# Performance work log

Hardware: AMD Instinct MI355X
Metric: run time of the kernel (lower is better)

The kernel has to match this reference:

```python
"""Two-layer YOCO-style hybrid streaming-encoder trunk.

Layer 0 (self part): RMSNorm -> differential attention (two softmax maps per head,
learned lambda, per-head RMS sub-norm) with a shared T5 relative-position bias and a
block-causal chunk mask -> residual; RMSNorm -> squared-ReLU MLP -> residual.
Shared K/V: RMSNorm of the residual stream after the last mixer-A layer (including
its MLP) -> keys, values and per-head forget-gate cumulative log-decay, computed once.
Layer 1 (cross part): RMSNorm -> own query projection -> forgetting attention over the
shared K/V (logit[t,s] += c[t] - c[s], frame-causal s <= t) -> residual; RMSNorm ->
squared-ReLU MLP -> residual. Final RMSNorm.

Input x: (BATCH, SEQ, D_MODEL) float32. Output: (BATCH, SEQ, D_MODEL).
"""
import math
import jax, jax.numpy as jnp
from jax import lax

D_MODEL = 2048
BATCH = 2
SEQ = 16384
DEPTH = 2

CHUNK = 64
Q_BLOCK = 128
N_A_LAYERS = DEPTH // 2
N_B_LAYERS = DEPTH - N_A_LAYERS
HEAD_DIM = 128
DIFF_HEADS = D_MODEL // (2 * HEAD_DIM)
DIFF_VDIM = 2 * HEAD_DIM
FOX_HEADS = D_MODEL // HEAD_DIM
D_FF = 4 * D_MODEL
REL_BUCKETS = 32
REL_MAX_DIST = 128
NORM_EPS = 1e-6
SUBLN_EPS = 1e-5
NEG = -1e30


def rmsnorm(x, g, eps=NORM_EPS):
    xf = x.astype(jnp.float32)
    y = xf * lax.rsqrt(jnp.mean(xf * xf, axis=-1, keepdims=True) + eps)
    return (y * g.astype(jnp.float32)).astype(x.dtype)


def t5_bucket(rel):
    """Bidirectional T5 bucket of rel = key_pos - query_pos (int32)."""
    half = REL_BUCKETS // 2
    max_exact = half // 2
    ret = jnp.where(rel > 0, half, 0)
    n = jnp.abs(rel)
    nf = jnp.maximum(n, 1).astype(jnp.float32)
    large = max_exact + (jnp.log(nf / max_exact) / math.log(REL_MAX_DIST / max_exact)
                         * (half - max_exact)).astype(jnp.int32)
    large = jnp.minimum(large, half - 1)
    return ret + jnp.where(n < max_exact, n, large)


def diff_attention(h, w_qkv, lq1, lk1, lq2, lk2, subln_g, rel_table, lambda_init):
    """Differential attention with T5 bias and block-causal chunk mask.
    h: (B,S,D) normalised input. Returns per-head normalised outputs (B,S,D)."""
    B, S, _ = h.shape
    nb = S // Q_BLOCK
    q, k, v = jnp.split(h @ w_qkv, 3, axis=-1)
    q = q.reshape(B, nb, Q_BLOCK, DIFF_HEADS, 2, HEAD_DIM).transpose(1, 0, 3, 4, 2, 5)
    k = k.reshape(B, S, DIFF_HEADS, 2, HEAD_DIM).transpose(0, 2, 3, 1, 4)
    v = v.reshape(B, S, DIFF_HEADS, DIFF_VDIM).transpose(0, 2, 1, 3)
    f32 = jnp.float32
    lam = (jnp.exp(jnp.sum(lq1.astype(f32) * lk1.astype(f32)))
           - jnp.exp(jnp.sum(lq2.astype(f32) * lk2.astype(f32))) + lambda_init)
    key_pos = jnp.arange(S, dtype=jnp.int32)
    scale = HEAD_DIM ** -0.5

    def block(args):
        qi, bi = args
        q_pos = bi * Q_BLOCK + jnp.arange(Q_BLOCK, dtype=jnp.int32)
        s = jnp.einsum('bhcqd,bhckd->bhcqk', qi, k).astype(f32) * scale
        rel = key_pos[None, :] - q_pos[:, None]
        bias = jnp.transpose(rel_table[t5_bucket(rel)], (2, 0, 1)).astype(f32)
        mask = (key_pos[None, :] // CHUNK) <= (q_pos[:, None] // CHUNK)
        s = jnp.where(mask, s + bias[None, :, None], NEG)
        p = jax.nn.softmax(s, axis=-1)
        a = p[:, :, 0] - lam * p[:, :, 1]
        return jnp.einsum('bhqk,bhkv->bhqv', a.astype(v.dtype), v)

    o = lax.map(block, (q, jnp.arange(nb, dtype=jnp.int32)))
    o = rmsnorm(o, subln_g, SUBLN_EPS) * (1.0 - lambda_init)
    return o.transpose(1, 0, 3, 2, 4).reshape(B, S, D_MODEL)


def shared_kv(h, g, w_k, w_v, w_f, b_f):
    """Shared keys/values/cumulative log-forget from the residual stream."""
    B, S, _ = h.shape
    hn = rmsnorm(h, g)
    k = (hn @ w_k).reshape(B, S, FOX_HEADS, HEAD_DIM).transpose(0, 2, 1, 3)
    v = (hn @ w_v).reshape(B, S, FOX_HEADS, HEAD_DIM).transpose(0, 2, 1, 3)
    log_f = jax.nn.log_sigmoid((hn @ w_f + b_f).astype(jnp.float32))
    c = jnp.cumsum(log_f, axis=1).transpose(0, 2, 1)
    return k, v, c


def forgetting_attention(h, w_q, k, v, c):
    """FoX attention: softmax(q.k/sqrt(d) + c[t] - c[s]) over s <= t."""
    B, S, _ = h.shape
    nb = S // Q_BLOCK
    q = (h @ w_q).reshape(B, nb, Q_BLOCK, FOX_HEADS, HEAD_DIM).transpose(1, 0, 3, 2, 4)
    cq = c.reshape(B, FOX_HEADS, nb, Q_BLOCK).transpose(2, 0, 1, 3)
    key_pos = jnp.arange(S, dtype=jnp.int32)
    scale = HEAD_DIM ** -0.5

    def block(args):
        qi, ci, bi = args
        q_pos = bi * Q_BLOCK + jnp.arange(Q_BLOCK, dtype=jnp.int32)
        s = jnp.einsum('bhqd,bhkd->bhqk', qi, k).astype(jnp.float32) * scale
        mask = key_pos[None, :] <= q_pos[:, None]
        s = jnp.where(mask, s + ci[..., None] - c[:, :, None, :], NEG)
        p = jax.nn.softmax(s, axis=-1)
        return jnp.einsum('bhqk,bhkd->bhqd', p.astype(v.dtype), v)

    o = lax.map(block, (q, cq, jnp.arange(nb, dtype=jnp.int32)))
    return o.transpose(1, 0, 3, 2, 4).reshape(B, S, D_MODEL)


def sq_relu_mlp(h, w_in, w_out):
    return jnp.square(jax.nn.relu(h @ w_in)) @ w_out


def setup_inputs(seed: int = 0) -> dict:
    key = jax.random.key(seed)
    ks = jax.random.split(key, 24)
    D = D_MODEL
    nrm = jax.random.normal
    f32 = jnp.float32
    return {
        "x": nrm(ks[0], (BATCH, SEQ, D), f32),
        "rel_bias_table": 0.5 * nrm(ks[1], (REL_BUCKETS, DIFF_HEADS), f32),
        "attn_norm_g": 1.0 + 0.02 * nrm(ks[2], (DEPTH, D), f32),
        "mlp_norm_g": 1.0 + 0.02 * nrm(ks[3], (DEPTH, D), f32),
        "w_qkv_a": nrm(ks[4], (N_A_LAYERS, D, 3 * D), f32) * D ** -0.5,
        "lam_q1": 0.1 * nrm(ks[5], (N_A_LAYERS, HEAD_DIM), f32),
        "lam_k1": 0.1 * nrm(ks[6], (N_A_LAYERS, HEAD_DIM), f32),
        "lam_q2": 0.1 * nrm(ks[7], (N_A_LAYERS, HEAD_DIM), f32),
        "lam_k2": 0.1 * nrm(ks[8], (N_A_LAYERS, HEAD_DIM), f32),
        "subln_g": 1.0 + 0.02 * nrm(ks[9], (N_A_LAYERS, DIFF_VDIM), f32),
        "w_o_a": nrm(ks[10], (N_A_LAYERS, D, D), f32) * D ** -0.5,
        "kv_norm_g": 1.0 + 0.02 * nrm(ks[11], (D,), f32),
        "w_k_b": nrm(ks[12], (D, D), f32) * D ** -0.5,
        "w_v_b": nrm(ks[13], (D, D), f32) * D ** -0.5,
        "w_f_b": nrm(ks[14], (D, FOX_HEADS), f32) * D ** -0.5,
        "b_f_b": 2.0 + 0.1 * nrm(ks[15], (FOX_HEADS,), f32),
        "w_q_b": nrm(ks[16], (N_B_LAYERS, D, D), f32) * D ** -0.5,
        "w_o_b": nrm(ks[17], (N_B_LAYERS, D, D), f32) * D ** -0.5,
        "w_mlp_in": nrm(ks[18], (DEPTH, D, D_FF), f32) * D ** -0.5,
        "w_mlp_out": nrm(ks[19], (DEPTH, D_FF, D), f32) * D_FF ** -0.5,
        "final_norm_g": 1.0 + 0.02 * nrm(ks[20], (D,), f32),
    }


def reference(x, rel_bias_table, attn_norm_g, mlp_norm_g, w_qkv_a, lam_q1, lam_k1,
              lam_q2, lam_k2, subln_g, w_o_a, kv_norm_g, w_k_b, w_v_b, w_f_b, b_f_b,
              w_q_b, w_o_b, w_mlp_in, w_mlp_out, final_norm_g):
    h = x
    k_sh = v_sh = c_sh = None
    for layer in range(DEPTH):
        hn = rmsnorm(h, attn_norm_g[layer])
        if layer < N_A_LAYERS:
            i = layer
            lambda_init = 0.8 - 0.6 * math.exp(-0.3 * layer)
            o = diff_attention(hn, w_qkv_a[i], lam_q1[i], lam_k1[i], lam_q2[i], lam_k2[i],
                               subln_g[i], rel_bias_table, lambda_init)
            h = h + o @ w_o_a[i]
        else:
            j = layer - N_A_LAYERS
            if j == 0:
                k_sh, v_sh, c_sh = shared_kv(h, kv_norm_g, w_k_b, w_v_b, w_f_b, b_f_b)
            o = forgetting_attention(hn, w_q_b[j], k_sh, v_sh, c_sh)
            h = h + o @ w_o_b[j]
        hn = rmsnorm(h, mlp_norm_g[layer])
        h = h + sq_relu_mlp(hn, w_mlp_in[layer], w_mlp_out[layer])
    return rmsnorm(h, final_norm_g)
```

## Files before the change

### kernel.hip

```cpp
#include <hip/hip_runtime.h>
#include <hip/hip_cooperative_groups.h>
#include <cstdio>
#include <cstdint>
namespace cg = cooperative_groups;
namespace pg8 {
#define PG8_LAS __attribute__((address_space(3)))
typedef unsigned short bf16_t;
typedef short bf16x8 __attribute__((ext_vector_type(8)));
typedef float f32x4 __attribute__((ext_vector_type(4)));
typedef unsigned u32x4 __attribute__((ext_vector_type(4)));
constexpr int BM = 256, BK = 64, HALF = 128, HTB = HALF * BK * 2  , STAGE_BYTES = 8 * HTB, NXCD = 8, WGM = 8;

__host__ __device__ __forceinline__ int lds_byte(int r, int c) { const int st = (r >> 4) * 2 + (c >> 5), rr = r & 15, cc = c & 31, ob = rr * 64 + cc * 2; return st * 1024 + (ob ^ (((ob >> 9) & 1) << 5)); }
__host__ __device__ __forceinline__ void stage_rc(int b, int& R, int& C) { const int st = b / 1024, sb = b % 1024, swz = sb ^ (((sb >> 9) & 1) << 5); R = (st >> 1) * 16 + swz / 64; C = (st & 1) * 32 + (swz % 64) / 2; }
__host__ __device__ __forceinline__ int perm32(int rho) { const int n = rho >> 4, i = rho & 15; return 8 * (i >> 2) + 4 * n + (i & 3); }

struct Unit { int pm, pn; };
struct Gemm { const bf16_t* A; const bf16_t* Bt; int M, N, K; };

struct StaticOrder {
    int nM, nN, nwg, G, c;
    __host__ __device__ void init(int M, int N, int G_, int c_) { nM = M / BM; nN = N / BM; nwg = nM * nN; G = G_; c = c_; }
    __host__ __device__ bool next(int i, Unit& u) const {
        const long L = (long)i * G + c; if (L >= nwg) return false;
// ... 162 lines not shown
#ifndef PG8_ALIGN
#define PG8_ALIGN true
#endif
namespace att {
typedef unsigned short bf16;
typedef short bf16x8 __attribute__((ext_vector_type(8)));
typedef short s16x4 __attribute__((ext_vector_type(4)));
typedef float f32x16 __attribute__((ext_vector_type(16)));
typedef float f32x4 __attribute__((ext_vector_type(4)));
typedef unsigned u32x4 __attribute__((ext_vector_type(4)));
constexpr int D = 128, NW = 8, QBLK = 32, KVBLK = 64, QB = NW * QBLK, LDQ = 6144, LDO = 2048;
constexpr float SCALE = 0.08838834764831845f, THR = 8.f;
constexpr int SHM_V = KVBLK * D * 2, SHM_K = KVBLK * D * 2, NSLOT = 3;
constexpr int OFF_V = 0, OFF_K = NSLOT * SHM_V, OFF_WS = OFF_K + NSLOT * SHM_K, OFF_CL = OFF_WS + NW * 64 * 4, OFF_TB = OFF_CL + NSLOT * 256, LDS_BYTES = OFF_TB + 8192;
#define KSWZ(row, colB) ((row) * 256 + ((colB) ^ (((row) & 7) << 4)))
#define SBAR() __builtin_amdgcn_sched_barrier(0)
__device__ __forceinline__ int v_st(int k, int c) { const int kk = (k & ~0xC) | ((k & 4) << 1) | ((k & 8) >> 1); return ((kk >> 3) * 4 + (c >> 5)) * 512 + ((kk & 7) * 32 + (c & 31)) * 2; }
__device__ __forceinline__ int v_rd_base(int lane) { return ((lane & 3) << 3) | (((lane >> 2) & 3) << 6) | (((lane >> 4) & 1) << 5) | (((lane >> 5) & 1) << 8); }
constexpr int v_rd_off(int d0, int ks, int half) { return d0 * 512 + ks * 4096 + half * 2048; }
__device__ __forceinline__ int crow(int r, int hi) { return (r & 3) + 8 * (r >> 2) + 4 * hi; }
__device__ __forceinline__ unsigned cvtpk(float lo, float hi) { unsigned r; asm volatile("v_cvt_pk_bf16_f32 %0, %1, %2" : "=v"(r) : "v"(lo), "v"(hi)); return r; }
__device__ __forceinline__ void mask_tile(f32x16& p0, f32x16& p1, int dq, unsigned W) {
    const float NEG = -__builtin_inff();
#pragma unroll
    for (int r = 0; r < 16; ++r) { const int c = (r & 3) + 8 * (r >> 2);
        if ((unsigned)(dq - c) >= W) p0[r] = NEG;
        if ((unsigned)(dq - c - 32) >= W) p1[r] = NEG; }
}
__device__ __forceinline__ void add_bias(f32x16& p0, f32x16& p1, const float* tb, int relbase) {
    const float* t = tb + relbase;
#pragma unroll
    for (int r = 0; r < 16; ++r) { const int c = (r & 3) + 8 * (r >> 2); p0[r] += t[c]; p1[r] += t[c + 32]; }
}
__device__ __forceinline__ void partialSM(f32x16& p0, f32x16& p1, float& m_reg, float& mn, float& alpha) {
    float pmax = p0[0]; for (int r = 1; r < 16; ++r) pmax = fmaxf(pmax, p0[r]); for (int r = 0; r < 16; ++r) pmax = fmaxf(pmax, p1[r]);
    { auto rr = __builtin_amdgcn_permlane32_swap(__float_as_uint(pmax), __float_as_uint(pmax), false, false);
      pmax = fmaxf(__uint_as_float(rr[0]), __uint_as_float(rr[1])); }
    constexpr float C2 = 1.4426950408889634f * SCALE;
    if (__builtin_expect(__all((pmax - m_reg) * SCALE <= THR), 1)) { mn = m_reg; alpha = 1.f; }
    else { mn = fmaxf(m_reg, pmax); alpha = __builtin_amdgcn_exp2f((m_reg - mn) * C2); m_reg = mn; }
    const float mnL = -mn * C2;
    for (int r = 0; r < 16; ++r) p0[r] = fmaf(p0[r], C2, mnL); for (int r = 0; r < 16; ++r) p1[r] = fmaf(p1[r], C2, mnL);
    for (int r = 0; r < 16; ++r) p0[r] = __builtin_amdgcn_exp2f(p0[r]);
}
__device__ __forceinline__ void finishSM(f32x16& p0, f32x16& p1, float alpha, float& l_reg, bf16x8& pa0, bf16x8& pa1, bf16x8& pa2, bf16x8& pa3) {
    for (int r = 0; r < 16; ++r) p1[r] = __builtin_amdgcn_exp2f(p1[r]);
    float ps = 0; for (int r = 0; r < 16; ++r) ps += p0[r]; for (int r = 0; r < 16; ++r) ps += p1[r];
    { auto rr = __builtin_amdgcn_permlane32_swap(__float_as_uint(ps), __float_as_uint(ps), false, false);
      ps = __uint_as_float(rr[0]) + __uint_as_float(rr[1]); }
    l_reg = l_reg * alpha + ps;
#define PK4(P, B_, OUT) do { unsigned a0 = cvtpk(P[B_+0], P[B_+1]), a1 = cvtpk(P[B_+2], P[B_+3]);                          \
        unsigned b0 = cvtpk(P[B_+4], P[B_+5]), b1 = cvtpk(P[B_+6], P[B_+7]);                                             \
        auto r0 = __builtin_amdgcn_permlane32_swap(a0, b0, false, false); auto r1 = __builtin_amdgcn_permlane32_swap(a1, b1, false, false); \
        u32x4 w = {r0[0], r1[0], r0[1], r1[1]}; OUT = *reinterpret_cast<bf16x8*>(&w); } while (0)
    PK4(p0, 0, pa0); PK4(p0, 8, pa1); PK4(p1, 0, pa2); PK4(p1, 8, pa3);
#undef PK4
}
template <bool SK, int MODE>
__device__ __forceinline__ void qkt(f32x16& p0, f32x16& p1, const char* lds, int kslot  , int cslot  , int r32, int hi, const bf16x8* qr, bool act) {
    if (SK && !act) { const float NEG = -__builtin_inff();
#pragma unroll
        for (int r = 0; r < 16; ++r) { p0[r] = NEG; p1[r] = NEG; } return; }
    if (MODE == 1) { const float* cl = (const float*)(lds + OFF_CL) + cslot + 4 * hi;
#pragma unroll
        for (int g = 0; g < 4; ++g) { const f32x4 a = *(const f32x4*)(cl + 8 * g), b = *(const f32x4*)(cl + 32 + 8 * g);
            p0[4 * g] = a[0]; p0[4 * g + 1] = a[1]; p0[4 * g + 2] = a[2]; p0[4 * g + 3] = a[3];
            p1[4 * g] = b[0]; p1[4 * g + 1] = b[1]; p1[4 * g + 2] = b[2]; p1[4 * g + 3] = b[3]; } }
    else { p0 = f32x16{}; p1 = f32x16{}; }
    const char* K_lds = lds + OFF_K + kslot;
    const char* kb[4];
#pragma unroll
    for (int dd = 0; dd < 4; ++dd) kb[dd] = K_lds + KSWZ(r32, (dd * 16 + hi * 8) * 2);
#pragma unroll
    for (int d0 = 0; d0 < 8; ++d0) { const char* a = kb[d0 & 3] + (d0 >> 2) * 128;
        bf16x8 b0 = *reinterpret_cast<const bf16x8*>(a);
        bf16x8 b1 = *reinterpret_cast<const bf16x8*>(a + 32 * 256);
        p0 = __builtin_amdgcn_mfma_f32_32x32x16_bf16(b0, qr[d0], p0, 0, 0, 0);
        p1 = __builtin_amdgcn_mfma_f32_32x32x16_bf16(b1, qr[d0], p1, 0, 0, 0); }
}
template <bool SK>
__device__ __forceinline__ void pv_tile(f32x16* o, int vb0  , bf16x8 pa0, bf16x8 pa1, bf16x8 pa2, bf16x8 pa3, bool act) {
    if (SK && !act) return;
#define TRRD(dst, off) asm volatile("ds_read_b64_tr_b16 %0, %1 offset:%2" : "=&v"(dst) : "v"(vb0), "i"(off) : "memory")
#define PV_D0(d0) do { s16x4 l0, l1, l2, l3, h0, h1, h2, h3; constexpr int b_ = v_rd_off(d0, 0, 0); \
        TRRD(l0, b_); TRRD(h0, b_ + 2048); TRRD(l1, b_ + 4096); TRRD(h1, b_ + 6144); TRRD(l2, b_ + 8192); TRRD(h2, b_ + 10240); TRRD(l3, b_ + 12288); TRRD(h3, b_ + 14336); \
        asm volatile("s_waitcnt lgkmcnt(0)" ::: "memory"); SBAR(); \
        o[d0] = __builtin_amdgcn_mfma_f32_32x32x16_bf16(pa0, (bf16x8){l0[0], l0[1], l0[2], l0[3], h0[0], h0[1], h0[2], h0[3]}, o[d0], 0, 0, 0);   \
        o[d0] = __builtin_amdgcn_mfma_f32_32x32x16_bf16(pa1, (bf16x8){l1[0], l1[1], l1[2], l1[3], h1[0], h1[1], h1[2], h1[3]}, o[d0], 0, 0, 0);   \
        o[d0] = __builtin_amdgcn_mfma_f32_32x32x16_bf16(pa2, (bf16x8){l2[0], l2[1], l2[2], l2[3], h2[0], h2[1], h2[2], h2[3]}, o[d0], 0, 0, 0);   \
        o[d0] = __builtin_amdgcn_mfma_f32_32x32x16_bf16(pa3, (bf16x8){l3[0], l3[1], l3[2], l3[3], h3[0], h3[1], h3[2], h3[3]}, o[d0], 0, 0, 0); } while (0)
    PV_D0(0); PV_D0(1); PV_D0(2); PV_D0(3);
#undef PV_D0
#undef TRRD
}
struct BlockRef { const bf16* Q; const bf16* K; const bf16* V; bf16* O; const float* CB; int P0, jlo, h; };
__device__ __forceinline__ void glds16(const void* sbase, unsigned voff, unsigned lds_dst) { unsigned keep;
    asm volatile("s_mov_b32 %0, m0\n\ts_mov_b32 m0, %3\n\ts_nop 0\n\tglobal_load_lds_dwordx4 %1, %2\n\ts_mov_b32 m0, %0" : "=&s"(keep) : "v"(voff), "s"(sbase), "s"(lds_dst) : "memory"); }
__device__ __forceinline__ void glds4(const void* sbase, unsigned voff, unsigned lds_dst) { unsigned keep;
    asm volatile("s_mov_b32 %0, m0\n\ts_mov_b32 m0, %3\n\ts_nop 0\n\tglobal_load_lds_dword %1, %2\n\ts_mov_b32 m0, %0" : "=&s"(keep) : "v"(voff), "s"(sbase), "s"(lds_dst) : "memory"); }
#define WAIT_BAR(N) asm volatile("s_waitcnt vmcnt(" #N ") lgkmcnt(0)\n\ts_barrier" ::: "memory")
#define LD8(p) (*reinterpret_cast<const bf16x8*>(p))
template <int MODE>
__device__ __forceinline__ void attn_block(const BlockRef& cur, char* lds) {
    constexpr bool SK = (MODE == 0);
    constexpr int NDMA = (MODE == 1) ? 5 : 4;
    int tid = threadIdx.x; asm volatile("" : "+v"(tid));
    const int wid = __builtin_amdgcn_readfirstlane(tid >> 6), lane = tid & 63, r32 = lane & 31, hi = lane >> 5;
    const int j_lo = cur.jlo, NT = cur.P0 / KVBLK + QB / KVBLK - j_lo;
    const int qlo = cur.P0 + wid * QBLK, qm = qlo + r32 - 4 * hi;
    float* ws = (float*)(lds + OFF_WS) + wid * 64; float* li_l = ws, * al_l = ws + 32;
    const float* tbh = (const float*)(lds + OFF_TB) + cur.h * 256;
    float m_reg = -1e30f, l_reg = 0; f32x16 o[4] = {};
    const unsigned lds0 = (unsigned)(uintptr_t)lds;
    const int vb0 = (int)lds0 + OFF_V + v_rd_base(lane);
    unsigned koff0, koff1, voff0, voff1;
    { const int pc = wid * 2; int row = pc * 4 + (lane >> 4), c = (lane & 15) ^ (row & 7); koff0 = (unsigned)((row * LDQ + c * 8) * 2);
      row += 4; c = (lane & 15) ^ (row & 7); koff1 = (unsigned)((row * LDQ + c * 8) * 2);
      int st = 2 * pc + (lane >> 5), kk = ((st >> 2) << 3) | ((lane & 31) >> 2), k = (kk & ~0xC) | ((kk & 4) << 1) | ((kk & 8) >> 1); voff0 = (unsigned)((k * LDQ + (st & 3) * 32 + (lane & 3) * 8) * 2);
      st += 2; kk = ((st >> 2) << 3) | ((lane & 31) >> 2); k = (kk & ~0xC) | ((kk & 4) << 1) | ((kk & 8) >> 1); voff1 = (unsigned)((k * LDQ + (st & 3) * 32 + (lane & 3) * 8) * 2); }
    const unsigned kdst = lds0 + OFF_K + wid * 2048, vdst = lds0 + OFF_V + wid * 2048, cdst = lds0 + OFF_CL, lane4 = (unsigned)lane * 4u;
#define TILEB(t) ((size_t)(j_lo + (t)) * (KVBLK * LDQ * 2))
#define DMA_K(t, slot) do { const char* g_ = (const char*)cur.K + TILEB(t); glds16(g_, koff0, kdst + (slot)); glds16(g_, koff1, kdst + (slot) + 1024); \
                            if (MODE == 1) glds4(cur.CB + (size_t)(j_lo + (t)) * KVBLK, lane4, cdst + ((slot) >> 6)); } while (0)
#define DMA_V(t, slot) do { const char* g_ = (const char*)cur.V + TILEB(t); glds16(g_, voff0, vdst + (slot)); glds16(g_, voff1, vdst + (slot) + 1024); } while (0)
#define RESC(a) do { if (__any((a) < 1.f)) { if (hi == 0) al_l[r32] = (a); asm volatile("s_waitcnt lgkmcnt(0)" ::: "memory");              \
                     for (int d_ = 0; d_ < 4; ++d_) for (int r = 0; r < 16; ++r) o[d_][r] *= al_l[crow(r, hi)]; } } while (0)
#define KBASE(t) ((j_lo + (t)) * KVBLK)
#define ACT(t) (MODE == 0 ? (KBASE(t) <= qlo) : true)
#define MASKT(P0_, P1_, t) do { const int kb_ = KBASE(t);                                                                              \
        if (MODE == 1) { if (kb_ + KVBLK - 1 > qlo) mask_tile(P0_, P1_, qm - kb_, 0x40000000u); }                                       \
        else { if (kb_ <= qlo && kb_ + KVBLK - 1 - qlo >= -90) add_bias(P0_, P1_, tbh, kb_ - qm + 192); } } while (0)
    DMA_K(0, 0); DMA_V(0, 0); DMA_K(1, SHM_K);
    bf16x8 qr[8];
    { const unsigned qo = (unsigned)(((wid * QBLK + r32) * LDQ + hi * 8) * 2);
#pragma unroll
      for (int d0 = 0; d0 < 8; ++d0) qr[d0] = LD8((const char*)cur.Q + qo + d0 * 32); }
    WAIT_BAR(0);
    int sl_prev = 2 * SHM_K, sl_cur = 0, sl_nxt = SHM_K;
#define ROT() do { const int t_ = sl_prev; sl_prev = sl_cur; sl_cur = sl_nxt; sl_nxt = t_; } while (0)
    f32x16 pA0, pA1, pB0, pB1; float mnA, mnB, alA, alB; bf16x8 pa0, pa1, pa2, pa3;
    DMA_K(2, sl_prev); DMA_V(1, sl_nxt);
    SBAR(); qkt<SK, MODE>(pA0, pA1, lds, sl_cur, sl_cur >> 8, r32, hi, qr, ACT(0));
    MASKT(pA0, pA1, 0); partialSM(pA0, pA1, m_reg, mnA, alA);
    if (2 < NT) { if (MODE == 1) WAIT_BAR(5); else WAIT_BAR(4); } else WAIT_BAR(0);
    ROT();
#define STEP(PL, PX0, PX1, mnX, alX, PY0, PY1, alY, s) do {                                                                    \
        if ((PL) || (s) + 2 < NT) DMA_K((s) + 2, sl_prev);                                                                     \
        if ((PL) || (s) + 1 < NT) DMA_V((s) + 1, sl_nxt);                                                                      \
        SBAR(); qkt<(SK && !(PL)), MODE>(PX0, PX1, lds, sl_cur, sl_cur >> 8, r32, hi, qr, ACT(s));                             \
        finishSM(PY0, PY1, alY, l_reg, pa0, pa1, pa2, pa3); SBAR();                                                            \
        pv_tile<(SK && !(PL))>(o, vb0 + sl_prev, pa0, pa1, pa2, pa3, ACT((s) - 1)); if (!(PL)) MASKT(PX0, PX1, (s)); partialSM(PX0, PX1, m_reg, mnX, alX); \
        RESC(alX);                                                                                                             \
        if ((PL) || (s) + 2 < NT) { if (MODE == 1) WAIT_BAR(5); else WAIT_BAR(4); } else WAIT_BAR(0);                          \
        ROT(); } while (0)
    int s = 1;
    { const int NH = NT - (MODE == 0 ? 6 : 4) - 2;
      for (; s + 1 < NH; s += 2) {
        STEP(true, pB0, pB1, mnB, alB, pA0, pA1, alA, s);
        STEP(true, pA0, pA1, mnA, alA, pB0, pB1, alB, s + 1);
      } }
    for (; s + 1 < NT; s += 2) {
        STEP(false, pB0, pB1, mnB, alB, pA0, pA1, alA, s);
        STEP(false, pA0, pA1, mnA, alA, pB0, pB1, alB, s + 1);
    }
    if (s < NT) {
        STEP(false, pB0, pB1, mnB, alB, pA0, pA1, alA, s);
        finishSM(pB0, pB1, alB, l_reg, pa0, pa1, pa2, pa3); SBAR(); pv_tile<SK>(o, vb0 + sl_prev, pa0, pa1, pa2, pa3, ACT(NT - 1));
    } else {
        finishSM(pA0, pA1, alA, l_reg, pa0, pa1, pa2, pa3); SBAR(); pv_tile<SK>(o, vb0 + sl_prev, pa0, pa1, pa2, pa3, ACT(NT - 1));
    }
    if (hi == 0) li_l[r32] = l_reg; asm volatile("s_waitcnt lgkmcnt(0)" ::: "memory");
    float rli[16];
#pragma unroll
    for (int r = 0; r < 16; ++r) rli[r] = __builtin_amdgcn_rcpf(li_l[crow(r, hi)]);
    char* Ow = (char*)cur.O; const unsigned oo = (unsigned)(((wid * QBLK + 4 * hi) * LDO + r32) * 2);
#pragma unroll
    for (int r = 0; r < 16; ++r) { const unsigned orow = (unsigned)(((r & 3) + 8 * (r >> 2)) * LDO * 2);
#pragma unroll
        for (int d0 = 0; d0 < 4; ++d0) { const float v = o[d0][r] * rli[r];
            const float vn = __shfl_xor(v, 1);
            if ((r32 & 1) == 0) *(unsigned*)(Ow + (oo + orow + d0 * 64)) = cvtpk(v, vn); } }
    asm volatile("s_waitcnt lgkmcnt(0)\n\ts_barrier" ::: "memory");
#undef TILEB
#undef DMA_K
#undef DMA_V
#undef RESC
#undef KBASE
#undef ACT
#undef MASKT
#undef ROT
#undef STEP
}
#undef WAIT_BAR
#undef LD8
#undef SBAR
#undef KSWZ
}
#define GAS __attribute__((address_space(1)))
#define LAS __attribute__((address_space(3)))
typedef unsigned short bf16;
typedef unsigned v4u __attribute__((ext_vector_type(4)));
typedef unsigned v2u __attribute__((ext_vector_type(2)));
typedef float f32x4 __attribute__((ext_vector_type(4)));
constexpr int NWAVES = 8;
constexpr int BATCH = 2, SEQ = 16384, DM = 2048, TOK = BATCH * SEQ, FF = 8192, NQKV = 6144, NQKV1 = 6400, FH = 16;
constexpr float NORM_EPS = 1e-6f, SUBLN_EPS = 1e-5f, LAMBDA_INIT = 0.2f;
constexpr size_t MiB = 1u << 20;
constexpr size_t WS_F = 0, WS_CB = 2 * MiB;
constexpr size_t WS_WQKV0 = 4 * MiB, WS_WOA = 28 * MiB, WS_WMI0 = 36 * MiB, WS_WMO0 = 68 * MiB, WS_WQKV1 = 100 * MiB, WS_WOB = 126 * MiB, WS_WMI1 = 134 * MiB, WS_WMO1 = 166 * MiB;
constexpr size_t WS_NRM = 198 * MiB;
constexpr size_t WS_RS = 198 * MiB + 65536;
constexpr size_t WS_BAR = 199 * MiB;
constexpr size_t WS_HB = 712 * MiB;
constexpr size_t WS_QKV = 200 * MiB;
constexpr size_t WS_OC = 584 * MiB;
constexpr size_t WS_HID = 200 * MiB;
constexpr size_t WS_XN = 840 * MiB;
constexpr size_t WS_END = 968 * MiB;
constexpr int LDS_BYTES = 147456;

__device__ __forceinline__ unsigned char* launder_p(unsigned char* p) { asm volatile("" : "+s"(p)); return p; }
__device__ __forceinline__ unsigned f2bf(float f) { unsigned u = __builtin_bit_cast(unsigned, f); return (u + 0x7fffu + ((u >> 16) & 1u)) >> 16; }
__device__ __forceinline__ unsigned pk2(float lo, float hi) { return f2bf(lo) | (f2bf(hi) << 16); }
__device__ __forceinline__ float bf2f(unsigned short b) { return __builtin_bit_cast(float, (unsigned)b << 16); }
__device__ __forceinline__ float wave_sum(float v) {
#pragma unroll
    for (int o = 1; o < 64; o <<= 1) v += __shfl_xor(v, o);
    return v;
}
__device__ __forceinline__ void transpose_item(const float* W, int K, int N, bf16* WT, int row_off, const float* g, LAS float* scr, int item, int lane) {
    const int nblk = N / 32, kb = item / nblk, nb = item % nblk, k0 = 64 * kb, n0 = 32 * nb;
#pragma unroll 8
    for (int i = 0; i < 32; ++i) { const int kk = 2 * i + (lane >> 5); float v = W[(size_t)(k0 + kk) * N + n0 + (lane & 31)]; if (g) v *= g[k0 + kk]; scr[kk * 33 + (lane & 31)] = v; }
    asm volatile("s_waitcnt lgkmcnt(0)" ::: "memory");
    const int c = lane & 7;
#pragma unroll
    for (int j = 0; j < 4; ++j) { const int n = (lane >> 3) + 8 * j; const LAS float* s = scr + (8 * c) * 33 + n;
        v4u o; o.x = pk2(s[0 * 33], s[1 * 33]); o.y = pk2(s[2 * 33], s[3 * 33]); o.z = pk2(s[4 * 33], s[5 * 33]); o.w = pk2(s[6 * 33], s[7 * 33]);
        *(v4u*)(WT + (size_t)(row_off + n0 + n) * K + k0 + 8 * c) = o; }
    asm volatile("s_waitcnt lgkmcnt(0)" ::: "memory");
}
__device__ __forceinline__ void norm_row_to_bf16(const float* xrow, bf16* orow, int lane) {
    const f32x4* xr = (const f32x4*)xrow + lane;
    f32x4 v[8]; float s = 0.f;
#pragma unroll
    for (int j = 0; j < 8; ++j) { v[j] = xr[64 * j]; s += (v[j].x * v[j].x + v[j].y * v[j].y) + (v[j].z * v[j].z + v[j].w * v[j].w); }
    const float rstd = 1.f / sqrtf(wave_sum(s) * (1.f / DM) + NORM_EPS);
    v2u* o8 = (v2u*)orow + lane;
#pragma unroll
    for (int j = 0; j < 8; ++j) { v2u w; w.x = pk2(v[j].x * rstd, v[j].y * rstd); w.y = pk2(v[j].z * rstd, v[j].w * rstd); o8[64 * j] = w; }
}
__device__ __forceinline__ void norm_phase(const float* src, bf16* dst, int gw, int NGW, int lane) {
    for (int m = gw; m < TOK; m += NGW) norm_row_to_bf16(src + (size_t)m * DM, dst + (size_t)m * DM, lane);
}
__device__ __forceinline__ void final_norm_phase(float* io, const float* g, const float* rs, int gw, int NGW, int lane) {
    for (int m = gw; m < TOK; m += NGW) {
        f32x4* xr = (f32x4*)(io + (size_t)m * DM) + lane; const f32x4* gr = (const f32x4*)g + lane;
        const float rstd = 1.f / sqrtf(rs[m] * (1.f / DM) + NORM_EPS);
#pragma unroll
        for (int j = 0; j < 8; ++j) xr[64 * j] = xr[64 * j] * rstd * gr[64 * j];
    }
}
__device__ __forceinline__ void combine_phase(const bf16* OC, bf16* O, const float* lq1, const float* lk1, const float* lq2, const float* lk2, const float* sg, int gw, int NGW, int lane) {
    const float s1 = wave_sum(lq1[lane] * lk1[lane] + lq1[lane + 64] * lk1[lane + 64]), s2 = wave_sum(lq2[lane] * lk2[lane] + lq2[lane + 64] * lk2[lane + 64]);
    const float lam = expf(s1) - expf(s2) + LAMBDA_INIT;
    float gs[8];
#pragma unroll
    for (int e = 0; e < 8; ++e) gs[e] = sg[(lane & 31) * 8 + e] * (1.f - LAMBDA_INIT);
    for (int m = gw; m < TOK; m += NGW) {
        const v4u* a = (const v4u*)(OC + (size_t)m * DM) + lane; const v4u* b = (const v4u*)(OC + (size_t)TOK * DM + (size_t)m * DM) + lane; v4u* o = (v4u*)(O + (size_t)m * DM) + lane;
#pragma unroll
        for (int st = 0; st < 4; ++st) { const v4u av = a[64 * st], bv = b[64 * st]; float d[8]; float ss = 0.f;
#pragma unroll
            for (int e = 0; e < 4; ++e) { const unsigned aw = av[e], bw = bv[e];
                d[2 * e] = __builtin_bit_cast(float, aw << 16) - lam * __builtin_bit_cast(float, bw << 16);
                d[2 * e + 1] = __builtin_bit_cast(float, aw & 0xffff0000u) - lam * __builtin_bit_cast(float, bw & 0xffff0000u);
                ss += d[2 * e] * d[2 * e] + d[2 * e + 1] * d[2 * e + 1]; }
#pragma unroll
            for (int of = 1; of < 32; of <<= 1) ss += __shfl_xor(ss, of);
            const float rstd = 1.f / sqrtf(ss * (1.f / 256.f) + SUBLN_EPS);
            v4u w; w.x = pk2(d[0] * rstd * gs[0], d[1] * rstd * gs[1]); w.y = pk2(d[2] * rstd * gs[2], d[3] * rstd * gs[3]);
            w.z = pk2(d[4] * rstd * gs[4], d[5] * rstd * gs[5]); w.w = pk2(d[6] * rstd * gs[6], d[7] * rstd * gs[7]); o[64 * st] = w; }
    }
}
__device__ __forceinline__ void cumsum_phase(const float* F, const float* bfb, float* CB, LAS unsigned char* lds, int bx, int G, int tid) {
    LAS double* sc = (LAS double*)lds;
    for (int bh = bx; bh < BATCH * FH; bh += G) {
        const int b = bh / FH, h = bh % FH; const float bias = bfb[h];
        const float* fp = F + ((size_t)b * SEQ + (size_t)tid * 32) * FH + h;
        float ls[32]; double run = 0.0;
#pragma unroll
        for (int i = 0; i < 32; ++i) { const float x = fp[(size_t)i * FH] + bias; ls[i] = fminf(x, 0.f) - log1pf(expf(-fabsf(x))); run += (double)ls[i]; }
        sc[tid] = run; __syncthreads();
        int cur = 0;
        for (int of = 1; of < 512; of <<= 1) { double v = sc[cur * 512 + tid]; if (tid >= of) v += sc[cur * 512 + tid - of]; sc[(cur ^ 1) * 512 + tid] = v; cur ^= 1; __syncthreads(); }
        double acc = sc[cur * 512 + tid] - run;
        float* op = CB + (size_t)bh * SEQ + (size_t)tid * 32;
#pragma unroll
        for (int i = 0; i < 32; ++i) { acc += (double)ls[i]; op[i] = (float)(-acc * 11.313708498984761); }
        __syncthreads();
    }
}

__device__ __forceinline__ void rownorm_phase(const bf16* QKV, unsigned* NRM, int bx, int G, int tid) {
    for (int vw = bx; vw < 256; vw += G) {
        const int bh = vw >> 3, part = vw & 7, b = bh >> 4, h = bh & 15;
        const char* base = (const char*)(QKV + ((size_t)b * SEQ + (size_t)part * 2048) * NQKV + h * 128);
        const unsigned vo = (unsigned)(((tid >> 4) * NQKV + (tid & 15) * 8) * 2);
        float mq = 0.f, mk = 0.f;
#pragma unroll 4
        for (int it = 0; it < 64; ++it) {
            const char* rp = base + (size_t)it * 32 * NQKV * 2;
            const v4u qv = *(const v4u*)(rp + vo), kv = *(const v4u*)(rp + vo + 2048 * 2);
            float sq = 0.f, sk = 0.f;
#pragma unroll
            for (int e = 0; e < 4; ++e) { const float a0 = __builtin_bit_cast(float, qv[e] << 16), a1 = __builtin_bit_cast(float, qv[e] & 0xffff0000u), b0 = __builtin_bit_cast(float, kv[e] << 16), b1 = __builtin_bit_cast(float, kv[e] & 0xffff0000u);
                sq += a0 * a0 + a1 * a1; sk += b0 * b0 + b1 * b1; }
#pragma unroll
            for (int of = 1; of < 16; of <<= 1) { sq += __shfl_xor(sq, of); sk += __shfl_xor(sk, of); }
            mq = fmaxf(mq, sq); mk = fmaxf(mk, sk);
        }
// ... 64 lines not shown
        } else {
            XB_SPIN(xb_ld(&bar[XB_XGEN(b.x)]) == gen, bar);
            __builtin_amdgcn_fence(__ATOMIC_ACQUIRE, "agent");
            asm volatile("s_waitcnt vmcnt(0)" ::: "memory");
        }
    }
    __syncthreads();
}

struct Args { const float* in[21]; float* out; unsigned char* ws; };
template <int MODE> __device__ __forceinline__ bool attn_item(int i, int G, int bx, int& s, int& x) {
    constexpr int NS = MODE == 0 ? 64 : 32;
    if ((G & 7) == 0) { const int xcd = bx & 7, k = bx >> 3, kpx = G >> 3; const int idx = k + i * kpx; if (idx >= (NS / 8) * 32) return false; s = (idx >> 5) * 8 + xcd; x = idx & 31; return true; }
    const int L = bx + i * G; if (L >= NS * 32) return false; s = L >> 5; x = L & 31; return true;
}
template <int MODE> __device__ __forceinline__ att::BlockRef attn_ref(int s, int qb, int jlo, const bf16* QKV, bf16* Obuf, const float* CB) {
    att::BlockRef r; r.P0 = qb * 256; r.jlo = jlo;
    if (MODE == 0) { const int xcd = s & 7, sl = s >> 3, vh = sl & 1, c = (sl >> 1) & 1, bh = xcd * 2 + ((sl >> 2) & 1), b = bh >> 3, h = bh & 7;
        const bf16* base = QKV + (size_t)b * SEQ * NQKV;
        r.Q = base + (size_t)r.P0 * NQKV + h * 256 + c * 128; r.K = base + 2048 + h * 256 + c * 128; r.V = base + 4096 + h * 256 + vh * 128;
        r.O = Obuf + (size_t)c * TOK * DM + ((size_t)b * SEQ + r.P0) * DM + h * 256 + vh * 128; r.CB = nullptr; r.h = h; }
    else { const int b = s >> 4, h = s & 15; const bf16* base = QKV + (size_t)b * SEQ * NQKV;
        r.Q = base + (size_t)r.P0 * NQKV + h * 128; r.K = base + 2048 + h * 128; r.V = base + 4096 + h * 128;
        r.O = Obuf + ((size_t)b * SEQ + r.P0) * DM + h * 128; r.CB = CB + (size_t)s * SEQ; r.h = 0; }
    return r;
}
template <int MODE> __device__ __forceinline__ void attn_phase(char* lds, const bf16* QKV, bf16* Obuf, const float* CB, const unsigned* NRM, int G, int bx) {
    int* jt = (int*)(lds + att::OFF_TB);
    if (MODE == 1) {
        int tid = threadIdx.x; asm volatile("" : "+v"(tid)); const int w = __builtin_amdgcn_readfirstlane(tid >> 6), lane = tid & 63;
        if (tid < 64) jt[tid] = 0;
        __syncthreads();
        for (int e = w; e < 64; e += 8) { int s, x; if (!attn_item<MODE>(e >> 1, G, bx, s, x)) break;
            const int qb = (e & 1) ? 63 - x : x, jmax = qb * 4; const float* cb = CB + (size_t)s * SEQ;
            const float qn = sqrtf(__uint_as_float(NRM[s * 2])) * 1.01f, kn = sqrtf(__uint_as_float(NRM[s * 2 + 1])) * 1.01f;
            const float thr = cb[qb * 256] - 110.f * 11.313708498984761f - 2.f * qn * kn;
            int need = 0;
            for (int j0 = jmax - 1; j0 >= 0; j0 -= 64) { const int j = j0 - lane; const bool c = (j >= 0) && (cb[(j >= 0 ? j : 0) * 64 + 63] >= thr);
                const unsigned long long m = __ballot(c); const int n = __builtin_popcountll(m); need += n; if (n < 64) break; }
            if (lane == 0) jt[e] = jmax - need; }
        __syncthreads();
    }
    for (int i = 0; ; ++i) { int s, x; if (!attn_item<MODE>(i, G, bx, s, x)) break;
        for (int pass = 0; pass < 2; ++pass) {
            const int jl = (MODE == 1 && i < 32) ? jt[i * 2 + pass] : 0;
            const att::BlockRef cur = attn_ref<MODE>(s, pass ? 63 - x : x, jl, QKV, Obuf, CB);
            att::attn_block<MODE>(cur, lds); } }
}

__global__ void __launch_bounds__(NWAVES * 64, 2) yoco_fwd(Args args) {
    extern __shared__ __attribute__((aligned(16))) unsigned char lds[];
    cg::grid_group grid = cg::this_grid();
    LAS unsigned char* ldsl = (LAS unsigned char*)lds;
    const int G = gridDim.x, bx = blockIdx.x, NGW = G * NWAVES;
    int tid, lane, wave, gw;
#define FRESH() do { tid = threadIdx.x; asm volatile("" : "+v"(tid)); lane = tid & 63; wave = __builtin_amdgcn_readfirstlane(tid >> 6); gw = bx * NWAVES + wave; } while (0)
    FRESH();
#define WSP(T, off) ((T*)(launder_p(args.ws) + (off)))
#define Wqkv0 WSP(bf16, WS_WQKV0)
#define Woa WSP(bf16, WS_WOA)
#define Wmi0 WSP(bf16, WS_WMI0)
#define Wmo0 WSP(bf16, WS_WMO0)
#define Wqkv1 WSP(bf16, WS_WQKV1)
#define Wob WSP(bf16, WS_WOB)
#define Wmi1 WSP(bf16, WS_WMI1)
#define Wmo1 WSP(bf16, WS_WMO1)
#define QKV WSP(bf16, WS_QKV)
#define OC WSP(bf16, WS_OC)
#define HID WSP(bf16, WS_HID)
#define XN WSP(bf16, WS_XN)
#define Fb WSP(float, WS_F)
#define CB WSP(float, WS_CB)
#define NRM WSP(unsigned, WS_NRM)
#define RS WSP(float, WS_RS)
#define HB WSP(bf16, WS_HB)
#define out ((float*)launder_p((unsigned char*)args.out))
#define XIN ((const float*)launder_p((unsigned char*)args.in[0]))
    volatile LAS unsigned* xst = (volatile LAS unsigned*)(ldsl + LDS_BYTES - 64);
    if (tid < 2) xst[tid] = 0u;
    __syncthreads();
    const XcdBarrier xbar = xcd_barrier_post(WSP(unsigned, WS_BAR), xst);

    {
        LAS float* scr = (LAS float*)(ldsl + wave * 16384);
        bf16* const wqkv1 = Wqkv1;
        const float* ag = args.in[2]; const float* mg = args.in[3]; const float* kg = args.in[11];
        constexpr int I_QKV = (DM / 64) * (NQKV / 32), I_DD = (DM / 64) * (DM / 32), I_MI = (DM / 64) * (FF / 32), I_MO = (FF / 64) * (DM / 32);
        constexpr int NITEMS = I_QKV + 5 * I_DD + 2 * I_MI + 2 * I_MO;
        for (int it = gw; it < NITEMS; it += NGW) {
            int r = it;
            if (r < I_QKV) { transpose_item(args.in[4], DM, NQKV, Wqkv0, 0, ag, scr, r, lane); continue; } r -= I_QKV;
            if (r < I_DD) { transpose_item(args.in[10], DM, DM, Woa, 0, nullptr, scr, r, lane); continue; } r -= I_DD;
            if (r < I_DD) { transpose_item(args.in[16], DM, DM, wqkv1, 0, ag + DM, scr, r, lane); continue; } r -= I_DD;
            if (r < I_DD) { transpose_item(args.in[12], DM, DM, wqkv1, DM, kg, scr, r, lane); continue; } r -= I_DD;
            if (r < I_DD) { transpose_item(args.in[13], DM, DM, wqkv1, 2 * DM, kg, scr, r, lane); continue; } r -= I_DD;
            if (r < I_DD) { transpose_item(args.in[17], DM, DM, Wob, 0, nullptr, scr, r, lane); continue; } r -= I_DD;
            if (r < I_MI) { transpose_item(args.in[18], DM, FF, Wmi0, 0, mg, scr, r, lane); continue; } r -= I_MI;
            if (r < I_MI) { transpose_item(args.in[18] + (size_t)DM * FF, DM, FF, Wmi1, 0, mg + DM, scr, r, lane); continue; } r -= I_MI;
            if (r < I_MO) { transpose_item(args.in[19], FF, DM, Wmo0, 0, nullptr, scr, r, lane); continue; } r -= I_MO;
            transpose_item(args.in[19] + (size_t)FF * DM, FF, DM, Wmo1, 0, nullptr, scr, r, lane);
        }
        { const float* wf = args.in[14]; const int gt = bx * 512 + tid, NT_ = G * 512;
          for (int e = gt; e < (NQKV1 - NQKV) * DM; e += NT_) { const int n = e / DM, k = e % DM; wqkv1[(size_t)(NQKV + n) * DM + k] = (n < FH) ? (bf16)f2bf(wf[(size_t)k * FH + n] * kg[k]) : (bf16)0; } }
        if (bx == 0 && tid < 64) NRM[tid] = 0u;
        { float* rsz = RS; for (int e = bx * 512 + tid; e < 4 * TOK; e += G * 512) rsz[e] = 0.f; }
        norm_phase(XIN, XN, gw, NGW, lane);
    }
    grid.sync();
#define GSYNC() xcd_barrier(xbar)
#define GEMM_PHASE(EPI, A_, B_, N_, K_, ...) do { pg8::Gemm g{A_, B_, TOK, N_, K_}; pg8::StaticOrder S; S.init(TOK, N_, G, bx); EPI E{__VA_ARGS__}; \
        pg8::gemm_phase<EPI, pg8::StaticOrder, PG8_ALIGN, PG8_SP2>(ldsl, g, S, E); } while (0)
    typedef pg8::EpiX<0, false, false, false> EpiQKV0; typedef pg8::EpiX<3, true, false, false> EpiQKV1; typedef pg8::EpiX<1, true, false, false> EpiMlpIn;
    typedef pg8::EpiX<2, false, true, true> EpiRes; typedef pg8::EpiX<2, false, false, true> EpiResLast;
    GEMM_PHASE(EpiQKV0, XN, Wqkv0, NQKV, DM, QKV, NQKV, nullptr, nullptr, nullptr, nullptr, nullptr);
    GSYNC();
    {
      FRESH(); const float* tab = args.in[1]; float* tb = (float*)(lds + att::OFF_TB);
      for (int idx = tid; idx < 2048; idx += 512) { const int h = idx >> 8, rel = (idx & 255) - 192; const int n = rel < 0 ? -rel : rel;
          int bk = n < 8 ? n : 8 + (n >= 12) + (n >= 16) + (n >= 23) + (n >= 32) + (n >= 46) + (n >= 64) + (n >= 91); if (rel > 0) bk += 16;
          tb[idx] = (tab[bk * 8 + h] - tab[15 * 8 + h]) * 11.313708498984761f; }
      __syncthreads();
      attn_phase<0>((char*)lds, QKV, OC, nullptr, nullptr, G, bx);
    }
    GSYNC();
    FRESH(); combine_phase(OC, XN, args.in[5], args.in[6], args.in[7], args.in[8], args.in[9], gw, NGW, lane);
    GSYNC();
    GEMM_PHASE(EpiRes, XN, Woa, DM, DM, HB, DM, XIN, out, nullptr, nullptr, RS);
    GSYNC();
    GEMM_PHASE(EpiMlpIn, HB, Wmi0, FF, DM, HID, FF, nullptr, nullptr, nullptr, RS, nullptr);
    GSYNC();
    GEMM_PHASE(EpiRes, HID, Wmo0, DM, FF, XN, DM, out, out, nullptr, nullptr, RS + TOK);
    GSYNC();
    GEMM_PHASE(EpiQKV1, XN, Wqkv1, NQKV1, DM, QKV, NQKV, nullptr, nullptr, Fb, RS + TOK, nullptr);
    GSYNC();
    FRESH(); cumsum_phase(Fb, args.in[15], CB, ldsl, bx, G, tid);
    rownorm_phase(QKV, NRM, bx, G, tid);
    GSYNC();
    attn_phase<1>((char*)lds, QKV, XN, CB, NRM, G, bx);
    GSYNC();
    GEMM_PHASE(EpiRes, XN, Wob, DM, DM, HB, DM, out, out, nullptr, nullptr, RS + 2 * TOK);
    GSYNC();
    GEMM_PHASE(EpiMlpIn, HB, Wmi1, FF, DM, HID, FF, nullptr, nullptr, nullptr, RS + 2 * TOK, nullptr);
    GSYNC();
    GEMM_PHASE(EpiResLast, HID, Wmo1, DM, FF, nullptr, DM, out, out, nullptr, nullptr, RS + 3 * TOK);
    GSYNC();
    FRESH(); final_norm_phase(out, args.in[20], RS + 3 * TOK, gw, NGW, lane);
}

#undef out
#undef XIN
extern "C" void kernel_launch(void* const* d_in, const int* in_sizes, int n_in, void* d_out, int out_size, void* d_ws, size_t ws_size, hipStream_t stream) {
    static int grid = 0;
    if (grid == 0) {
        if (n_in != 21 || in_sizes[0] != TOK * DM || out_size != TOK * DM || ws_size < WS_END) { fprintf(stderr, "kernel_launch: unexpected shapes (n_in %d, in0 %d, out %d, ws %zu)\n", n_in, n_in > 0 ? in_sizes[0] : -1, out_size, ws_size); grid = -1; return; }
        int dev = 0, cus = 0, per_cu = 0;
        (void)hipGetDevice(&dev); (void)hipDeviceGetAttribute(&cus, hipDeviceAttributeMultiprocessorCount, dev);
        if (hipFuncSetAttribute((const void*)yoco_fwd, hipFuncAttributeMaxDynamicSharedMemorySize, LDS_BYTES) != hipSuccess) { fprintf(stderr, "kernel_launch: hipFuncSetAttribute failed\n"); grid = -1; return; }
        if (hipOccupancyMaxActiveBlocksPerMultiprocessor(&per_cu, (const void*)yoco_fwd, NWAVES * 64, LDS_BYTES) != hipSuccess || per_cu < 1) { fprintf(stderr, "kernel_launch: occupancy query gives %d\n", per_cu); per_cu = 1; }
        (void)hipGetLastError();
        grid = cus > 0 ? cus : 256;
    }
    if (grid < 0) return;
    if (hipMemsetAsync((char*)d_ws + WS_BAR, 0, 16384, stream) != hipSuccess) { fprintf(stderr, "kernel_launch: hipMemsetAsync failed\n"); return; }
    Args a{};
    for (int i = 0; i < 21; ++i) a.in[i] = (const float*)d_in[i];
    a.out = (float*)d_out; a.ws = (unsigned char*)d_ws;
    void* kargs[] = {&a};
    hipError_t e = hipLaunchCooperativeKernel((const void*)yoco_fwd, dim3(grid), dim3(NWAVES * 64), kargs, LDS_BYTES, stream);
    if (e != hipSuccess) fprintf(stderr, "kernel_launch: cooperative launch failed: %s (grid %d)\n", hipGetErrorString(e), grid);
}
// ... 1 lines not shown
```

Baseline: 11.69 ms.

## Double-buffer PV transposed LDS reads and widen weight transpose tiles to 64x64

The PV tile now issues the transposed LDS reads for the next head-dim slice before running the MFMAs on the current one. It alternates two register sets and waits with a partial lgkmcnt, so LDS latency overlaps matrix work instead of a full wait per slice. Separately, the weight-transpose prologue processes 64x64 tiles with 16-byte vector global loads and a 65-stride LDS scratch, replacing 64x32 tiles with scalar loads. The per-wave scratch stride grows to fit the larger tile. The cost is more VGPR pressure in the attention loop and more LDS per wave in the prologue.

```diff
diff --git a/kernel.hip b/kernel.hip
--- a/kernel.hip
+++ b/kernel.hip
@@ -268,15 +268,29 @@
 __device__ __forceinline__ void pv_tile(f32x16* o, int vb0  , bf16x8 pa0, bf16x8 pa1, bf16x8 pa2, bf16x8 pa3, bool act) {
     if (SK && !act) return;
 #define TRRD(dst, off) asm volatile("ds_read_b64_tr_b16 %0, %1 offset:%2" : "=&v"(dst) : "v"(vb0), "i"(off) : "memory")
-#define PV_D0(d0) do { s16x4 l0, l1, l2, l3, h0, h1, h2, h3; constexpr int b_ = v_rd_off(d0, 0, 0); \
-        TRRD(l0, b_); TRRD(h0, b_ + 2048); TRRD(l1, b_ + 4096); TRRD(h1, b_ + 6144); TRRD(l2, b_ + 8192); TRRD(h2, b_ + 10240); TRRD(l3, b_ + 12288); TRRD(h3, b_ + 14336); \
-        asm volatile("s_waitcnt lgkmcnt(0)" ::: "memory"); SBAR(); \
-        o[d0] = __builtin_amdgcn_mfma_f32_32x32x16_bf16(pa0, (bf16x8){l0[0], l0[1], l0[2], l0[3], h0[0], h0[1], h0[2], h0[3]}, o[d0], 0, 0, 0);   \
-        o[d0] = __builtin_amdgcn_mfma_f32_32x32x16_bf16(pa1, (bf16x8){l1[0], l1[1], l1[2], l1[3], h1[0], h1[1], h1[2], h1[3]}, o[d0], 0, 0, 0);   \
-        o[d0] = __builtin_amdgcn_mfma_f32_32x32x16_bf16(pa2, (bf16x8){l2[0], l2[1], l2[2], l2[3], h2[0], h2[1], h2[2], h2[3]}, o[d0], 0, 0, 0);   \
-        o[d0] = __builtin_amdgcn_mfma_f32_32x32x16_bf16(pa3, (bf16x8){l3[0], l3[1], l3[2], l3[3], h3[0], h3[1], h3[2], h3[3]}, o[d0], 0, 0, 0); } while (0)
-    PV_D0(0); PV_D0(1); PV_D0(2); PV_D0(3);
-#undef PV_D0
+#define RD_D0(d0, L0, H0, L1, H1, L2, H2, L3, H3) do { constexpr int b_ = v_rd_off(d0, 0, 0); \
+        TRRD(L0, b_); TRRD(H0, b_ + 2048); TRRD(L1, b_ + 4096); TRRD(H1, b_ + 6144); TRRD(L2, b_ + 8192); TRRD(H2, b_ + 10240); TRRD(L3, b_ + 12288); TRRD(H3, b_ + 14336); } while (0)
+#define MM_D0(d0, L0, H0, L1, H1, L2, H2, L3, H3) do { \
+        o[d0] = __builtin_amdgcn_mfma_f32_32x32x16_bf16(pa0, (bf16x8){L0[0], L0[1], L0[2], L0[3], H0[0], H0[1], H0[2], H0[3]}, o[d0], 0, 0, 0);   \
+        o[d0] = __builtin_amdgcn_mfma_f32_32x32x16_bf16(pa1, (bf16x8){L1[0], L1[1], L1[2], L1[3], H1[0], H1[1], H1[2], H1[3]}, o[d0], 0, 0, 0);   \
+        o[d0] = __builtin_amdgcn_mfma_f32_32x32x16_bf16(pa2, (bf16x8){L2[0], L2[1], L2[2], L2[3], H2[0], H2[1], H2[2], H2[3]}, o[d0], 0, 0, 0);   \
+        o[d0] = __builtin_amdgcn_mfma_f32_32x32x16_bf16(pa3, (bf16x8){L3[0], L3[1], L3[2], L3[3], H3[0], H3[1], H3[2], H3[3]}, o[d0], 0, 0, 0); } while (0)
+    s16x4 al0, ah0, al1, ah1, al2, ah2, al3, ah3, bl0, bh0, bl1, bh1, bl2, bh2, bl3, bh3;
+    SBAR();
+    RD_D0(0, al0, ah0, al1, ah1, al2, ah2, al3, ah3);
+    RD_D0(1, bl0, bh0, bl1, bh1, bl2, bh2, bl3, bh3);
+    asm volatile("s_waitcnt lgkmcnt(8)" ::: "memory"); SBAR();
+    MM_D0(0, al0, ah0, al1, ah1, al2, ah2, al3, ah3); SBAR();
+    RD_D0(2, al0, ah0, al1, ah1, al2, ah2, al3, ah3);
+    asm volatile("s_waitcnt lgkmcnt(8)" ::: "memory"); SBAR();
+    MM_D0(1, bl0, bh0, bl1, bh1, bl2, bh2, bl3, bh3); SBAR();
+    RD_D0(3, bl0, bh0, bl1, bh1, bl2, bh2, bl3, bh3);
+    asm volatile("s_waitcnt lgkmcnt(8)" ::: "memory"); SBAR();
+    MM_D0(2, al0, ah0, al1, ah1, al2, ah2, al3, ah3); SBAR();
+    asm volatile("s_waitcnt lgkmcnt(0)" ::: "memory"); SBAR();
+    MM_D0(3, bl0, bh0, bl1, bh1, bl2, bh2, bl3, bh3);
+#undef MM_D0
+#undef RD_D0
 #undef TRRD
 }
 struct BlockRef { const bf16* Q; const bf16* K; const bf16* V; bf16* O; const float* CB; int P0, jlo, h; };
@@ -415,14 +429,18 @@
     return v;
 }
 __device__ __forceinline__ void transpose_item(const float* W, int K, int N, bf16* WT, int row_off, const float* g, LAS float* scr, int item, int lane) {
-    const int nblk = N / 32, kb = item / nblk, nb = item % nblk, k0 = 64 * kb, n0 = 32 * nb;
-#pragma unroll 8
-    for (int i = 0; i < 32; ++i) { const int kk = 2 * i + (lane >> 5); float v = W[(size_t)(k0 + kk) * N + n0 + (lane & 31)]; if (g) v *= g[k0 + kk]; scr[kk * 33 + (lane & 31)] = v; }
+    const int nblk = N / 64, kb = item / nblk, nb = item % nblk, k0 = 64 * kb, n0 = 64 * nb, kr = lane >> 4, nq = lane & 15;
+    f32x4 v[16];
+#pragma unroll
+    for (int i = 0; i < 16; ++i) v[i] = *(const f32x4*)(W + (size_t)(k0 + 4 * i + kr) * N + n0 + 4 * nq);
+#pragma unroll
+    for (int i = 0; i < 16; ++i) { const int kk = 4 * i + kr; f32x4 t = v[i]; if (g) t = t * g[k0 + kk];
+        scr[(4 * nq + 0) * 65 + kk] = t[0]; scr[(4 * nq + 1) * 65 + kk] = t[1]; scr[(4 * nq + 2) * 65 + kk] = t[2]; scr[(4 * nq + 3) * 65 + kk] = t[3]; }
     asm volatile("s_waitcnt lgkmcnt(0)" ::: "memory");
     const int c = lane & 7;
 #pragma unroll
-    for (int j = 0; j < 4; ++j) { const int n = (lane >> 3) + 8 * j; const LAS float* s = scr + (8 * c) * 33 + n;
-        v4u o; o.x = pk2(s[0 * 33], s[1 * 33]); o.y = pk2(s[2 * 33], s[3 * 33]); o.z = pk2(s[4 * 33], s[5 * 33]); o.w = pk2(s[6 * 33], s[7 * 33]);
+    for (int j = 0; j < 8; ++j) { const int n = (lane >> 3) + 8 * j; const LAS float* sp = scr + n * 65 + 8 * c;
+        v4u o; o.x = pk2(sp[0], sp[1]); o.y = pk2(sp[2], sp[3]); o.z = pk2(sp[4], sp[5]); o.w = pk2(sp[6], sp[7]);
         *(v4u*)(WT + (size_t)(row_off + n0 + n) * K + k0 + 8 * c) = o; }
     asm volatile("s_waitcnt lgkmcnt(0)" ::: "memory");
 }
@@ -653,10 +671,10 @@
     const XcdBarrier xbar = xcd_barrier_post(WSP(unsigned, WS_BAR), xst);
 
     {
-        LAS float* scr = (LAS float*)(ldsl + wave * 16384);
+        LAS float* scr = (LAS float*)(ldsl + wave * 16640);
         bf16* const wqkv1 = Wqkv1;
         const float* ag = args.in[2]; const float* mg = args.in[3]; const float* kg = args.in[11];
-        constexpr int I_QKV = (DM / 64) * (NQKV / 32), I_DD = (DM / 64) * (DM / 32), I_MI = (DM / 64) * (FF / 32), I_MO = (FF / 64) * (DM / 32);
+        constexpr int I_QKV = (DM / 64) * (NQKV / 64), I_DD = (DM / 64) * (DM / 64), I_MI = (DM / 64) * (FF / 64), I_MO = (FF / 64) * (DM / 64);
         constexpr int NITEMS = I_QKV + 5 * I_DD + 2 * I_MI + 2 * I_MO;
         for (int it = gw; it < NITEMS; it += NGW) {
             int r = it;
```

Result: no change. 11.61 ms (-0.7%).
